# Optimization experiments

Hardware: AMD Instinct MI355X
Metric: run time of the kernel (lower is better)

The kernel has to match this reference:

```python
import math
import jax, jax.numpy as jnp
from jax import lax
import numpy as np


D_MODEL = 2048
BATCH = 8
SEQ = 2048
DEPTH = 2

GRID_W = 64
CTX_LEN = 256
MIX_WIDTH = D_MODEL
ATT_WIDTH = MIX_WIDTH // 2
ATT_V_DIM = 128
ATT_QK_DIM = 64
ATT_HEADS = ATT_WIDTH // ATT_V_DIM
MLSTM_WIDTH = MIX_WIDTH - ATT_WIDTH
MLSTM_V_DIM = 256
MLSTM_QK_DIM = 128
MLSTM_HEADS = MLSTM_WIDTH // MLSTM_V_DIM
MLSTM_CHUNK = 64
CONV_WIDTH = 3
GATE_SOFTCAP = 15.0
ROPE_BASE = 10000.0
Q_BLOCK = 128
EPS = 1e-6

IN_SPLITS = (
    ATT_HEADS * 2 * ATT_QK_DIM,
    ATT_HEADS * 2 * ATT_QK_DIM,
    ATT_WIDTH,
    ATT_WIDTH,
    MLSTM_HEADS * MLSTM_QK_DIM,
    MLSTM_HEADS * MLSTM_QK_DIM,
    MLSTM_WIDTH,
    MLSTM_WIDTH,
    MLSTM_WIDTH,
    4 * MLSTM_HEADS,
)
IN_COLS = sum(IN_SPLITS)


def rms_norm(x, w):
    xf = x.astype(jnp.float32)
    y = xf * lax.rsqrt(jnp.mean(xf * xf, axis=-1, keepdims=True) + EPS)
    return (y * w.astype(jnp.float32)).astype(x.dtype)


def split_cols(p):
    idx = np.cumsum(IN_SPLITS)[:-1].tolist()
    return jnp.split(p, idx, axis=-1)


def axial_rope_tables(n_tokens):
    rows = n_tokens // GRID_W
    row = jnp.repeat(jnp.arange(rows), GRID_W).astype(jnp.float32)
    col = jnp.tile(jnp.arange(GRID_W), rows).astype(jnp.float32)
    n_freq = ATT_QK_DIM // 4
    inv = ROPE_BASE ** (-jnp.arange(n_freq, dtype=jnp.float32) / n_freq)
    ang = jnp.concatenate([row[:, None] * inv, col[:, None] * inv], axis=-1)
    return jnp.cos(ang), jnp.sin(ang)


def apply_rope(x, cos, sin):
    xf = x.astype(jnp.float32)
    x1, x2 = xf[..., 0::2], xf[..., 1::2]
    c = cos[:, None, None, :]
    s = sin[:, None, None, :]
    out = jnp.stack([x1 * c - x2 * s, x1 * s + x2 * c], axis=-1).reshape(x.shape)
    return out.astype(x.dtype)


def diff_softmax_mix(q, k, v, lam):
    s = jnp.einsum('bqhcd,bkhcd->bhcqk', q, k).astype(jnp.float32) * (ATT_QK_DIM ** -0.5)
    p = jax.nn.softmax(s, axis=-1)
    a = p[:, :, 0] - lam * p[:, :, 1]
    return jnp.einsum('bhqk,bkhe->bqhe', a.astype(v.dtype), v)


def diff_attention_branch(lat, ctx, lam_q1, lam_k1, lam_q2, lam_k2, subln_w, layer_idx, need_ctx_out):
    q, k, v, g = lat
    qc, kc, vc, gc = ctx
    B, T = q.shape[:2]
    f32 = jnp.float32
    lam_init = 0.8 - 0.6 * math.exp(-0.3 * layer_idx)
    lam = (jnp.exp(jnp.sum(lam_q1.astype(f32) * lam_k1.astype(f32)))
           - jnp.exp(jnp.sum(lam_q2.astype(f32) * lam_k2.astype(f32))) + lam_init)
    qk_heads = lambda t: t.reshape(t.shape[0], t.shape[1], ATT_HEADS, 2, ATT_QK_DIM)
    v_heads = lambda t: t.reshape(t.shape[0], t.shape[1], ATT_HEADS, ATT_V_DIM)
    cos, sin = axial_rope_tables(T)
    q = apply_rope(qk_heads(q), cos, sin)
    k = apply_rope(qk_heads(k), cos, sin)
    kc, vc = qk_heads(kc), v_heads(vc)
    k_all = jnp.concatenate([kc, k], axis=1)
    v_all = jnp.concatenate([vc, v_heads(v)], axis=1)
    n_blocks = T // Q_BLOCK
    q_blocks = jnp.swapaxes(q.reshape(B, n_blocks, Q_BLOCK, ATT_HEADS, 2, ATT_QK_DIM), 0, 1)
    o = lax.map(lambda qb: diff_softmax_mix(qb, k_all, v_all, lam), q_blocks)
    o = jnp.swapaxes(o, 0, 1).reshape(B, T, ATT_HEADS, ATT_V_DIM)

    def finish(o, gate):
        o = rms_norm(o, subln_w) * (1.0 - lam_init)
        return o.reshape(o.shape[0], o.shape[1], ATT_WIDTH) * jax.nn.silu(gate)

    y = finish(o, g)
    yc = finish(diff_softmax_mix(qk_heads(qc), kc, vc, lam), gc) if need_ctx_out else None
    return y, yc


def short_conv(x, w, b):
    pad = CONV_WIDTH // 2
    T = x.shape[1]
    xp = jnp.pad(x, ((0, 0), (pad, pad), (0, 0)))
    y = b
    for j in range(CONV_WIDTH):
        y = y + w[j] * xp[:, j:j + T]
    return y


def mlstm_chunkwise(q, k, v, ig, lf, state):
    B, H, T, _ = q.shape
    dv = v.shape[-1]
    nc = T // MLSTM_CHUNK

    def chunks(t):
        return jnp.moveaxis(t.reshape(B, H, nc, MLSTM_CHUNK, *t.shape[3:]), 2, 0)

    tril = jnp.tril(jnp.ones((MLSTM_CHUNK, MLSTM_CHUNK), dtype=bool))

    def step(carry, xs):
        C, n, m = carry
        qc, kc, vc, ic, fc = xs
        b = jnp.cumsum(fc, axis=-1)
        logw = jnp.where(tril, b[..., :, None] - b[..., None, :] + ic[..., None, :], -jnp.inf)
        inter = b + m[..., None]
        m_row = jnp.maximum(inter, jnp.max(logw, axis=-1))
        w = jnp.exp(logw - m_row[..., None])
        s = jnp.einsum('bhld,bhsd->bhls', qc, kc) * w
        sc = jnp.exp(inter - m_row)
        numer = sc[..., None] * jnp.einsum('bhld,bhde->bhle', qc, C) + jnp.einsum('bhls,bhse->bhle', s, vc)
        denom = sc * jnp.einsum('bhld,bhd->bhl', qc, n) + jnp.sum(s, axis=-1)
        h = numer / jnp.maximum(jnp.abs(denom), jnp.exp(-m_row))[..., None]
        b_last = b[..., -1]
        g = b_last[..., None] - b + ic
        m_new = jnp.maximum(b_last + m, jnp.max(g, axis=-1))
        wk = jnp.exp(g - m_new[..., None])
        decay = jnp.exp(b_last + m - m_new)
        C_new = decay[..., None, None] * C + jnp.einsum('bhsd,bhse->bhde', wk[..., None] * kc, vc)
        n_new = decay[..., None] * n + jnp.einsum('bhs,bhsd->bhd', wk, kc)
        return (C_new, n_new, m_new), h

    state, h = lax.scan(step, state, (chunks(q), chunks(k), chunks(v), chunks(ig), chunks(lf)))
    h = jnp.moveaxis(h, 0, 2).reshape(B, H, T, dv)
    return h, state


def mlstm_branch(lat, ctx, conv_w, conv_b, i_bias, f_bias, head_norm_w, need_ctx_out):
    f32 = jnp.float32

    def prep(q, k, v, gates):
        qk = jax.nn.silu(short_conv(jnp.concatenate([q, k], axis=-1), conv_w, conv_b))
        q, k = jnp.split(qk, 2, axis=-1)
        B, T = q.shape[:2]
        heads = lambda t, d: t.reshape(B, T, MLSTM_HEADS, d).transpose(0, 2, 1, 3).astype(f32)
        q = heads(q, MLSTM_QK_DIM)
        k = heads(k, MLSTM_QK_DIM) * (MLSTM_QK_DIM ** -0.5)
        v = heads(v, MLSTM_V_DIM)
        gp = gates.astype(f32).reshape(B, T, 2, 2, MLSTM_HEADS)
        cap = lambda t: GATE_SOFTCAP * jnp.tanh(t / GATE_SOFTCAP)
        ig = cap(gp[:, :, 0] + i_bias.astype(f32))
        lf = jax.nn.log_sigmoid(cap(gp[:, :, 1] + f_bias.astype(f32)))
        return q, k, v, ig.transpose(2, 0, 3, 1), lf.transpose(2, 0, 3, 1)

    ql, kl, vl, igl, lfl = prep(lat[0], lat[1], lat[2], lat[5])
    qc, kc, vc, igc, lfc = prep(ctx[0], ctx[1], ctx[2], ctx[5])
    B = ql.shape[0]
    h_lat, h_ctx = [], []
    for d in range(2):
        flip = (lambda t: jnp.flip(t, axis=2)) if d == 1 else (lambda t: t)
        state0 = (jnp.zeros((B, MLSTM_HEADS, MLSTM_QK_DIM, MLSTM_V_DIM), f32),
                  jnp.zeros((B, MLSTM_HEADS, MLSTM_QK_DIM), f32),
                  jnp.zeros((B, MLSTM_HEADS), f32))
        hc, state = mlstm_chunkwise(flip(qc), flip(kc), flip(vc), flip(igc[d]), flip(lfc[d]), state0)
        hl, _ = mlstm_chunkwise(flip(ql), flip(kl), flip(vl), flip(igl[d]), flip(lfl[d]), state)
        h_lat.append(flip(hl))
        h_ctx.append(flip(hc))

    def finish(h, o, g):
        Bh, H, T, dv = h.shape
        h = rms_norm(h.transpose(0, 2, 1, 3), head_norm_w.reshape(H, dv)).reshape(Bh, T, H * dv)
        return h.astype(o.dtype) * jax.nn.sigmoid(o) * jax.nn.silu(g)

    y = finish(h_lat[0] + h_lat[1], lat[3], lat[4])
    yc = finish(h_ctx[0] + h_ctx[1], ctx[3], ctx[4]) if need_ctx_out else None
    return y, yc


def hybrid_layer(x, xc, mod, mod_c, w_in, w_out, norm_pre, norm_post,
                 lam_q1, lam_k1, lam_q2, lam_k2, attn_subln,
                 conv_w, conv_b, i_bias, f_bias, mlstm_norm, layer_idx, need_ctx_out):
    shift, scale, gate = jnp.split(mod, 3, axis=-1)
    shift_c, scale_c, gate_c = jnp.split(mod_c, 3, axis=-1)
    h = rms_norm(x, norm_pre) * (1.0 + scale[:, None]) + shift[:, None]
    hc = rms_norm(xc, norm_pre) * (1.0 + scale_c) + shift_c
    pl = split_cols(h @ w_in)
    pc = split_cols(hc @ w_in)
    ya, yac = diff_attention_branch(pl[:4], pc[:4], lam_q1, lam_k1, lam_q2, lam_k2,
                                    attn_subln, layer_idx, need_ctx_out)
    ym, ymc = mlstm_branch(pl[4:], pc[4:], conv_w, conv_b, i_bias, f_bias, mlstm_norm, need_ctx_out)
    y = jnp.concatenate([ya, ym], axis=-1) @ w_out
    x = x + gate[:, None] * rms_norm(y, norm_post)
    if need_ctx_out:
        yc = jnp.concatenate([yac, ymc], axis=-1) @ w_out
        xc = xc + gate_c * rms_norm(yc, norm_post)
    return x, xc


def setup_inputs(seed: int = 0) -> dict:
    key = jax.random.key(seed)
    ks = jax.random.split(key, 20)
    f32 = jnp.float32
    nrm = lambda k, shape: jax.random.normal(k, shape, dtype=f32)
    return {
        'x': nrm(ks[0], (BATCH, SEQ, D_MODEL)),
        'c': nrm(ks[1], (BATCH, D_MODEL)),
        'ctx': nrm(ks[2], (BATCH, CTX_LEN, D_MODEL)),
        'c_ctx': nrm(ks[3], (D_MODEL,)),
        'w_ada': nrm(ks[4], (DEPTH, D_MODEL, 3 * D_MODEL)) * (0.5 * D_MODEL ** -0.5),
        'b_ada': nrm(ks[5], (DEPTH, 3 * D_MODEL)) * 0.02,
        'norm_pre': 1.0 + 0.05 * nrm(ks[6], (DEPTH, D_MODEL)),
        'norm_post': 1.0 + 0.05 * nrm(ks[7], (DEPTH, D_MODEL)),
        'w_in': nrm(ks[8], (DEPTH, D_MODEL, IN_COLS)) * (D_MODEL ** -0.5),
        'w_out': nrm(ks[9], (DEPTH, MIX_WIDTH, D_MODEL)) * (MIX_WIDTH ** -0.5),
        'lam_q1': 0.1 * nrm(ks[10], (DEPTH, ATT_QK_DIM)),
        'lam_k1': 0.1 * nrm(ks[11], (DEPTH, ATT_QK_DIM)),
        'lam_q2': 0.1 * nrm(ks[12], (DEPTH, ATT_QK_DIM)),
        'lam_k2': 0.1 * nrm(ks[13], (DEPTH, ATT_QK_DIM)),
        'attn_subln': 1.0 + 0.05 * nrm(ks[14], (DEPTH, ATT_V_DIM)),
        'conv_w': nrm(ks[15], (DEPTH, CONV_WIDTH, 2 * MLSTM_HEADS * MLSTM_QK_DIM)) * (CONV_WIDTH ** -0.5),
        'conv_b': 0.02 * nrm(ks[16], (DEPTH, 2 * MLSTM_HEADS * MLSTM_QK_DIM)),
        'i_bias': 0.1 * nrm(ks[17], (DEPTH, 2, MLSTM_HEADS)),
        'f_bias': jnp.linspace(3.0, 6.0, MLSTM_HEADS, dtype=f32) + 0.1 * nrm(ks[18], (DEPTH, 2, MLSTM_HEADS)),
        'mlstm_norm': 1.0 + 0.05 * nrm(ks[19], (DEPTH, MLSTM_WIDTH)),
    }


def reference(x, c, ctx, c_ctx, w_ada, b_ada, norm_pre, norm_post, w_in, w_out,
              lam_q1, lam_k1, lam_q2, lam_k2, attn_subln, conv_w, conv_b,
              i_bias, f_bias, mlstm_norm):
    xc = ctx
    sc = jax.nn.silu(c)
    sc_ctx = jax.nn.silu(c_ctx)
    for l in range(DEPTH):
        mod = sc @ w_ada[l] + b_ada[l]
        mod_c = sc_ctx @ w_ada[l] + b_ada[l]
        x, xc = hybrid_layer(x, xc, mod, mod_c, w_in[l], w_out[l], norm_pre[l], norm_post[l],
                             lam_q1[l], lam_k1[l], lam_q2[l], lam_k2[l], attn_subln[l],
                             conv_w[l], conv_b[l], i_bias[l], f_bias[l], mlstm_norm[l],
                             l, l < DEPTH - 1)
    return x
```

## Files before the change

### kernel.hip

```cpp
#include <hip/hip_runtime.h>
#include <hip/hip_cooperative_groups.h>
#include <stdint.h>
#include <math.h>

#define DEVI __device__ __forceinline__
typedef unsigned short bf16_t;

constexpr int DM = 2048, NBATCH = 8, SEQ = 2048, CTXL = 256;
constexpr int NLAT = NBATCH * SEQ, NCTX = NBATCH * CTXL, NTOK = NLAT + NCTX;
constexpr int INC = 8208, NP = 8192, MODW = 6144;
constexpr int C_QA = 0, C_KA = 1024, C_VA = 2048, C_GA = 3072, C_QB = 4096, C_KB = 4608, C_VB = 5120, C_OB = 6144, C_GB = 7168;
constexpr float EPS = 1e-6f;
constexpr int LDS_PHASE_BYTES = 155648;

constexpr size_t MiB = (size_t)1 << 20;
constexpr size_t WS_CTL = 0, WS_MOD = 1 * MiB, WS_SC = WS_MOD + 512 * 1024, WS_ROPE = 2 * MiB, WS_GATES = 3 * MiB, WS_WOUT = 8 * MiB,
                 WS_WIN = 24 * MiB, WS_XC = 56 * MiB, WS_H = 72 * MiB, WS_HM = 144 * MiB, WS_P = 216 * MiB, WS_END = 504 * MiB;

DEVI int opaque_tid() { int t = threadIdx.x; asm volatile("" : "+v"(t)); return t; }
DEVI float bf2f(bf16_t v) { return __uint_as_float(((unsigned)v) << 16); }
DEVI bf16_t f2bf(float f) { unsigned u = __float_as_uint(f); return (bf16_t)((u + 0x7fffu + ((u >> 16) & 1u)) >> 16); }
DEVI unsigned pk2(float lo, float hi) { return (unsigned)f2bf(lo) | ((unsigned)f2bf(hi) << 16); }
DEVI float row16_sum(float v) {
    v += __builtin_bit_cast(float, __builtin_amdgcn_update_dpp(0, __builtin_bit_cast(int, v), 0xB1, 0xF, 0xF, false));
    v += __builtin_bit_cast(float, __builtin_amdgcn_update_dpp(0, __builtin_bit_cast(int, v), 0x4E, 0xF, 0xF, false));
    v += __builtin_bit_cast(float, __builtin_amdgcn_update_dpp(0, __builtin_bit_cast(int, v), 0x141, 0xF, 0xF, false));
    v += __builtin_bit_cast(float, __builtin_amdgcn_update_dpp(0, __builtin_bit_cast(int, v), 0x140, 0xF, 0xF, false));
    return v;
}
DEVI float rl_f(float v, int l) { return __builtin_bit_cast(float, __builtin_amdgcn_readlane(__builtin_bit_cast(int, v), l)); }
DEVI float wave_sum(float v) { v = row16_sum(v); return (rl_f(v, 0) + rl_f(v, 16)) + (rl_f(v, 32) + rl_f(v, 48)); }
DEVI float half_sum(float v, int hi) { v = row16_sum(v); const float a = rl_f(v, 0) + rl_f(v, 16), b = rl_f(v, 32) + rl_f(v, 48); return hi ? b : a; }
DEVI float silu_f(float x) { return x / (1.f + expf(-x)); }
DEVI float sigmoid_f(float x) { return 1.f / (1.f + expf(-x)); }


DEVI void transpose_item(const float* __restrict__ W, int ldw, int K, int N, bf16_t* __restrict__ WT, float* scr, int item, int lane) {
    const int nblk = N / 32, kb = item / nblk, nb = item % nblk, k0 = 64 * kb, n0 = 32 * nb;
    float tv[32];
#pragma unroll
    for (int i = 0; i < 32; ++i) tv[i] = W[(size_t)(k0 + 2 * i + (lane >> 5)) * ldw + n0 + (lane & 31)];
#pragma unroll
    for (int i = 0; i < 32; ++i) scr[(2 * i + (lane >> 5)) * 33 + (lane & 31)] = tv[i];
    asm volatile("s_waitcnt lgkmcnt(0)" ::: "memory");
    const int c = lane & 7;
#pragma unroll
    for (int j = 0; j < 4; ++j) {
        const int n = (lane >> 3) + 8 * j; const float* s = scr + (8 * c) * 33 + n;
        uint4 o; o.x = pk2(s[0 * 33], s[1 * 33]); o.y = pk2(s[2 * 33], s[3 * 33]); o.z = pk2(s[4 * 33], s[5 * 33]); o.w = pk2(s[6 * 33], s[7 * 33]);
        *(uint4*)(WT + (size_t)(n0 + n) * K + k0 + 8 * c) = o;
    }
    asm volatile("s_waitcnt lgkmcnt(0)" ::: "memory");
}

namespace pg8 {
#define PG8_LAS __attribute__((address_space(3)))
typedef unsigned short bf16_t;
typedef short bf16x8 __attribute__((ext_vector_type(8)));
typedef float f32x4 __attribute__((ext_vector_type(4)));
typedef unsigned u32x4 __attribute__((ext_vector_type(4)));
constexpr int BM = 256, BK = 64, HALF = 128, HTB = HALF * BK * 2  , STAGE_BYTES = 8 * HTB, NXCD = 8, WGM = 8;

__host__ __device__ __forceinline__ int lds_byte(int r, int c) { const int st = (r >> 4) * 2 + (c >> 5), rr = r & 15, cc = c & 31, ob = rr * 64 + cc * 2; return st * 1024 + (ob ^ (((ob >> 9) & 1) << 5)); }
__host__ __device__ __forceinline__ void stage_rc(int b, int& R, int& C) { const int st = b / 1024, sb = b % 1024, swz = sb ^ (((sb >> 9) & 1) << 5); R = (st >> 1) * 16 + swz / 64; C = (st & 1) * 32 + (swz % 64) / 2; }
__host__ __device__ __forceinline__ int perm32(int rho) { const int n = rho >> 4, i = rho & 15; return 8 * (i >> 2) + 4 * n + (i & 3); }

struct Unit { int pm, pn; };
struct Gemm { const bf16_t* A; const bf16_t* Bt; int M, N, K; };

struct StaticOrder {
    int nM, nN, nwg, G, c;
    __host__ __device__ void init(int M, int N, int G_, int c_) { nM = M / BM; nN = N / BM; nwg = nM * nN; G = G_; c = c_; }
// ... 207 lines not shown
#pragma unroll
  for (int r = 0; r < 16; ++r) p1[r] = __builtin_amdgcn_exp2f(p1[r]);
  float ps = 0;
#pragma unroll
  for (int r = 0; r < 16; ++r) ps += p0[r];
#pragma unroll
  for (int r = 0; r < 16; ++r) ps += p1[r];
  { auto rr = __builtin_amdgcn_permlane32_swap(__float_as_uint(ps), __float_as_uint(ps), false, false);
    ps = __uint_as_float(rr[0]) + __uint_as_float(rr[1]); }
  l_reg = l_reg * alpha + ps;
#define PK4(P, BASE, OUT) do { unsigned a0 = cvtpk(P[BASE + 0], P[BASE + 1]), a1 = cvtpk(P[BASE + 2], P[BASE + 3]);   \
    unsigned b0 = cvtpk(P[BASE + 4], P[BASE + 5]), b1 = cvtpk(P[BASE + 6], P[BASE + 7]);                              \
    auto r0 = __builtin_amdgcn_permlane32_swap(a0, b0, false, false); auto r1 = __builtin_amdgcn_permlane32_swap(a1, b1, false, false); \
    u32x4 w = {r0[0], r1[0], r0[1], r1[1]}; OUT = *reinterpret_cast<bf16x8*>(&w); } while (0)
  PK4(p0, 0, pa0); PK4(p0, 8, pa1); PK4(p1, 0, pa2); PK4(p1, 8, pa3);
#undef PK4
}
__device__ __forceinline__ void qkt(f32x16& p0, f32x16& p1, const char* Ks, const bf16x8* qr, const f32x16& negm, int r32, int hi, int sub) {
#pragma unroll
  for (int d0 = 0; d0 < 4; ++d0) { const int cb = (sub * 64 + d0 * 16 + hi * 8) * 2;
    const bf16x8 b0 = *reinterpret_cast<const bf16x8*>(Ks + KSWZ(r32, cb));
    const bf16x8 b1 = *reinterpret_cast<const bf16x8*>(Ks + KSWZ(32 + r32, cb));
    if (d0 == 0) { p0 = __builtin_amdgcn_mfma_f32_32x32x16_bf16(b0, qr[0], negm, 0, 0, 0); p1 = __builtin_amdgcn_mfma_f32_32x32x16_bf16(b1, qr[0], negm, 0, 0, 0); }
    else { p0 = __builtin_amdgcn_mfma_f32_32x32x16_bf16(b0, qr[d0], p0, 0, 0, 0); p1 = __builtin_amdgcn_mfma_f32_32x32x16_bf16(b1, qr[d0], p1, 0, 0, 0); } }
}
__device__ __forceinline__ void qkt_lds(f32x16& p0, f32x16& p1, const char* Ks, const char* qrow  , float mh, int r32, int hi, int sub) {
#pragma unroll
  for (int r = 0; r < 16; ++r) { p0[r] = -mh; p1[r] = -mh; }
#pragma unroll
  for (int d0 = 0; d0 < 4; ++d0) { const int cb = (sub * 64 + d0 * 16 + hi * 8) * 2;
    const bf16x8 qf = *reinterpret_cast<const bf16x8*>(qrow + d0 * 32);
    const bf16x8 b0 = *reinterpret_cast<const bf16x8*>(Ks + KSWZ(r32, cb));
    const bf16x8 b1 = *reinterpret_cast<const bf16x8*>(Ks + KSWZ(32 + r32, cb));
    p0 = __builtin_amdgcn_mfma_f32_32x32x16_bf16(b0, qf, p0, 0, 0, 0);
    p1 = __builtin_amdgcn_mfma_f32_32x32x16_bf16(b1, qf, p1, 0, 0, 0); }
}
__device__ __forceinline__ void partialSM2(f32x16& p0, f32x16& p1, float& mhat, float& alpha) {
  float a = fmaxf(fmaxf(p0[0], p0[1]), p1[0]), b2 = fmaxf(fmaxf(p0[2], p0[3]), p1[1]); a = fmaxf(fmaxf(a, p1[2]), p1[3]);
#pragma unroll
  for (int r = 4; r < 16; r += 4) { a = fmaxf(fmaxf(a, p0[r]), p0[r + 1]); b2 = fmaxf(fmaxf(b2, p0[r + 2]), p0[r + 3]); a = fmaxf(fmaxf(a, p1[r]), p1[r + 1]); b2 = fmaxf(fmaxf(b2, p1[r + 2]), p1[r + 3]); }
  float rm = fmaxf(a, b2);
  { auto rr = __builtin_amdgcn_permlane32_swap(__float_as_uint(rm), __float_as_uint(rm), false, false);
    rm = fmaxf(__uint_as_float(rr[0]), __uint_as_float(rr[1])); }
  alpha = 1.f;
  if (__builtin_expect(__any(rm > THRL), 0)) {
    const float dl = fmaxf(rm, 0.f); mhat += dl;
#pragma unroll
    for (int r = 0; r < 16; ++r) { p0[r] -= dl; p1[r] -= dl; }
    alpha = __builtin_amdgcn_exp2f(-dl);
  }
#pragma unroll
  for (int r = 0; r < 16; ++r) p0[r] = __builtin_amdgcn_exp2f(p0[r]);
}
__device__ __forceinline__ int v_st(int k, int c) { const int kk = (k & ~0xC) | ((k & 4) << 1) | ((k & 8) >> 1); return ((kk >> 3) * 4 + (c >> 5)) * 512 + ((kk & 7) * 32 + (c & 31)) * 2; }
__device__ __forceinline__ int v_rd_base(int lane) { return ((lane & 3) << 3) | (((lane >> 2) & 3) << 6) | (((lane >> 4) & 1) << 5) | (((lane >> 5) & 1) << 8); }
constexpr int v_rd_off(int d0, int ks, int half) { return d0 * 512 + ks * 4096 + half * 2048; }
template <int OFF> __device__ __forceinline__ s16x4 tr_read(int vb) {
  s16x4 r; asm volatile("ds_read_b64_tr_b16 %0, %1 offset:%2" : "=&v"(r) : "v"(vb), "i"(OFF) : "memory"); return r;
}
template <int D0> __device__ __forceinline__ void pv_one(f32x16& od, int vb, bf16x8 pa0, bf16x8 pa1, bf16x8 pa2, bf16x8 pa3) {
  const s16x4 l0 = tr_read<v_rd_off(D0, 0, 0)>(vb), h0 = tr_read<v_rd_off(D0, 0, 1)>(vb), l1 = tr_read<v_rd_off(D0, 1, 0)>(vb), h1 = tr_read<v_rd_off(D0, 1, 1)>(vb);
  const s16x4 l2 = tr_read<v_rd_off(D0, 2, 0)>(vb), h2 = tr_read<v_rd_off(D0, 2, 1)>(vb), l3 = tr_read<v_rd_off(D0, 3, 0)>(vb), h3 = tr_read<v_rd_off(D0, 3, 1)>(vb);
  asm volatile("s_waitcnt lgkmcnt(0)" ::: "memory"); SBAR();
#define PK(L, H) (bf16x8){L[0], L[1], L[2], L[3], H[0], H[1], H[2], H[3]}
  od = __builtin_amdgcn_mfma_f32_32x32x16_bf16(pa0, PK(l0, h0), od, 0, 0, 0);
  od = __builtin_amdgcn_mfma_f32_32x32x16_bf16(pa1, PK(l1, h1), od, 0, 0, 0);
  od = __builtin_amdgcn_mfma_f32_32x32x16_bf16(pa2, PK(l2, h2), od, 0, 0, 0);
  od = __builtin_amdgcn_mfma_f32_32x32x16_bf16(pa3, PK(l3, h3), od, 0, 0, 0);
#undef PK
}
__device__ __forceinline__ void pv_d0(f32x16* o, int vb, bf16x8 pa0, bf16x8 pa1, bf16x8 pa2, bf16x8 pa3) {
  pv_one<0>(o[0], vb, pa0, pa1, pa2, pa3); pv_one<1>(o[1], vb, pa0, pa1, pa2, pa3); pv_one<2>(o[2], vb, pa0, pa1, pa2, pa3); pv_one<3>(o[3], vb, pa0, pa1, pa2, pa3);
}
__device__ __forceinline__ long ktile_row(int b, int t) { return t < 4 ? (long)(NLAT + b * CTXL + 64 * t) : (long)(b * SEQ + 64 * (t - 4)); }

constexpr int QROWS2 = 256, QT_ROWB = 272, QT_OFF = 2 * SHM_V + 2 * SHM_K + NW * 64 * 4, SHM_ATTN2 = QT_OFF + NW * 32 * QT_ROWB;
static_assert(SHM_ATTN2 <= LDS_PHASE_BYTES, "attention LDS map");
__device__ __forceinline__ void attn_unit2(const bf16_t* __restrict__ Pm, bf16_t* __restrict__ Y, long qrow0, int b, int hh, int NT, float lam, float lam_init,
                                           const float* __restrict__ subln, char* lds) {
  const int tid = opaque_tid(), wid = __builtin_amdgcn_readfirstlane(tid >> 6), lane = tid & 63, r32 = lane & 31, hi = lane >> 5;
  char* V_lds = lds; char* K_lds = lds + 2 * SHM_V;
  float* ws = (float*)(lds + 2 * SHM_V + 2 * SHM_K) + wid * 64; float* li_l = ws; float* al_l = ws + 32;
  char* qt = lds + QT_OFF + wid * (32 * QT_ROWB);
  const long wrow0 = qrow0 + wid * QBLK;
#pragma unroll
  for (int c8 = 0; c8 < 8; ++c8) { const int row = c8 * 4 + (lane >> 4), ch = lane & 15;
    *(uint4*)(qt + row * QT_ROWB + ch * 16) = *(const uint4*)(Pm + (wrow0 + row) * NP + C_QA + hh * 128 + ch * 8); }
  float mh0 = 0.f, mh1 = 0.f, l0 = 0.f, l1 = 0.f; f32x16 o0[4] = {}, o1[4] = {};
  const int vb0 = (int)(uintptr_t)V_lds + v_rd_base(lane);
  const unsigned ldsb = (unsigned)(uintptr_t)lds + (unsigned)(wid * 2048);
#define SDMA(t, bb) do { const char* tb_ = (const char*)(Pm + ktile_row(b, (t)) * NP + hh * 128); int ln_ = lane; asm volatile("" : "+v"(ln_)); \
    _Pragma("unroll") for (int i2 = 0; i2 < 2; ++i2) { const int sl = (wid * 2 + i2) * 64 + ln_; \
      const int krow = sl >> 4, kch = (sl & 15) ^ (krow & 7); const int kof = (krow * NP + C_KA + kch * 8) * 2; \
      const int kk = (sl >> 7) * 8 + ((sl & 31) >> 2), vc = ((sl >> 5) & 3) * 32 + (sl & 3) * 8, vk = (kk & ~0xC) | ((kk & 4) << 1) | ((kk & 8) >> 1); const int vof = (vk * NP + C_VA + vc) * 2; \
    __builtin_amdgcn_global_load_lds((const unsigned*)(tb_ + vof), (__attribute__((address_space(3))) unsigned*)(ldsb + (unsigned)((bb) * SHM_V + i2 * 1024)), 16, 0, 0); \
    __builtin_amdgcn_global_load_lds((const unsigned*)(tb_ + kof), (__attribute__((address_space(3))) unsigned*)(ldsb + (unsigned)(2 * SHM_V + (bb) * SHM_K + i2 * 1024)), 16, 0, 0); } } while (0)
#define RESC(o, a) do { if (__any((a) < 1.f)) { if (hi == 0) al_l[r32] = (a); asm volatile("s_waitcnt lgkmcnt(0)" ::: "memory"); \
    _Pragma("unroll") for (int d = 0; d < 4; ++d) _Pragma("unroll") for (int r = 0; r < 16; ++r) o[d][r] *= al_l[crow(r, hi)]; } } while (0)
#define SUBSTEP(SUB, MH, LSUM, OACC, KB, VB) do { \
    f32x16 p0, p1; float al; bf16x8 pa0, pa1, pa2, pa3; \
    qkt_lds(p0, p1, (KB), qt + r32 * QT_ROWB + ((SUB) * 64 + hi * 8) * 2, (MH), r32, hi, (SUB)); \
    partialSM2(p0, p1, (MH), al); \
    RESC(OACC, al); \
    finishSM(p0, p1, al, (LSUM), pa0, pa1, pa2, pa3); SBAR(); \
    pv_d0((OACC), (VB), pa0, pa1, pa2, pa3); SBAR(); } while (0)
  SDMA(0, 0); asm volatile("s_waitcnt vmcnt(0)" ::: "memory"); __syncthreads();
  for (int t = 0; t < NT; ++t) {
    const int cur = t & 1;
    if (t + 1 < NT) SDMA(t + 1, cur ^ 1);
    SBAR();
    SUBSTEP(0, mh0, l0, o0, K_lds + cur * SHM_K, vb0 + cur * SHM_V);
    SUBSTEP(1, mh1, l1, o1, K_lds + cur * SHM_K, vb0 + cur * SHM_V);
    asm volatile("s_waitcnt vmcnt(0)" ::: "memory");
    __syncthreads();
  }
  if (hi == 0) { li_l[r32] = l0; al_l[r32] = l1; } asm volatile("s_waitcnt lgkmcnt(0)" ::: "memory");
#pragma unroll
  for (int c8 = 0; c8 < 8; ++c8) { const int row = c8 * 4 + (lane >> 4), ch = lane & 15;
    *(uint4*)(qt + row * QT_ROWB + ch * 16) = *(const uint4*)(Pm + (wrow0 + row) * NP + C_GA + hh * 128 + ch * 8); }
  float ss[16];
#pragma unroll
  for (int r = 0; r < 16; ++r) { const float ra = __builtin_amdgcn_rcpf(li_l[crow(r, hi)]), rb = lam * __builtin_amdgcn_rcpf(al_l[crow(r, hi)]); float a = 0.f;
#pragma unroll
    for (int d0 = 0; d0 < 4; ++d0) { o0[d0][r] = o0[d0][r] * ra - o1[d0][r] * rb; a += o0[d0][r] * o0[d0][r]; }
    ss[r] = a; }
#pragma unroll
  for (int r = 0; r < 16; ++r) {
    ss[r] = rsqrtf(half_sum(ss[r], hi) * (1.f / 128.f) + EPS) * (1.f - lam_init);
  }
  float sw[4];
#pragma unroll
  for (int d0 = 0; d0 < 4; ++d0) sw[d0] = subln[d0 * 32 + r32];
  asm volatile("s_waitcnt vmcnt(0) lgkmcnt(0)" ::: "memory");
#pragma unroll
  for (int r = 0; r < 16; ++r) { bf16_t* tp = (bf16_t*)(qt + crow(r, hi) * QT_ROWB) + r32;
#pragma unroll
    for (int d0 = 0; d0 < 4; ++d0) { const float g = bf2f(tp[d0 * 32]); tp[d0 * 32] = f2bf(o0[d0][r] * ss[r] * sw[d0] * (g / (1.f + __expf(-g)))); } }
  asm volatile("s_waitcnt lgkmcnt(0)" ::: "memory");
#pragma unroll
  for (int c8 = 0; c8 < 8; ++c8) { const int row = c8 * 4 + (lane >> 4), ch = lane & 15;
    *(uint4*)(Y + (wrow0 + row) * DM + hh * 128 + ch * 8) = *(const uint4*)(qt + row * QT_ROWB + ch * 16); }
  asm volatile("s_waitcnt lgkmcnt(0)" ::: "memory");
#undef SDMA
#undef RESC
#undef SUBSTEP
}
__device__ __forceinline__ void attn_phase(const bf16_t* __restrict__ Pm, bf16_t* __restrict__ Y, const float* lq1, const float* lk1, const float* lq2, const float* lk2,
                                           const float* __restrict__ subln, float lam_init, bool ctx_out, unsigned* qcnt  ,
                                           volatile __attribute__((address_space(3))) unsigned* bcast, char* lds) {
  const int tid = opaque_tid(), lane = tid & 63;
  const float lam = rl_f(expf(wave_sum(lq1[lane] * lk1[lane])) - expf(wave_sum(lq2[lane] * lk2[lane])) + lam_init, 0);
  const int G = gridDim.x, bx = blockIdx.x; const int vcu = (G % 8 == 0) ? (bx % 8) * (G / 8) + bx / 8 : bx;
  const int g0 = (G == 256) ? (vcu >> 5) : (bx & 7);
  const int nun = 64 + (ctx_out ? 8 : 0);
  for (int gi = 0; gi < 8; ++gi) {
    const int g = (g0 + gi) & 7;
    for (;;) {
      if (tid == 0) bcast[0] = __hip_atomic_fetch_add(qcnt + 64 * g, 1u, __ATOMIC_RELAXED, __HIP_MEMORY_SCOPE_AGENT);
      __syncthreads();
      const int u = (int)bcast[0];
      __syncthreads();
      if (u >= nun) break;
      if (u < 64) { const int bh = g * 8 + (u >> 3), qb = u & 7, b = bh >> 3, hh = bh & 7; attn_unit2(Pm, Y, (long)b * SEQ + qb * QROWS2, b, hh, 36, lam, lam_init, subln, lds); }
      else { const int bh = g * 8 + (u - 64), b = bh >> 3, hh = bh & 7; attn_unit2(Pm, Y, (long)NLAT + b * CTXL, b, hh, 4, lam, lam_init, subln, lds); }
    }
  }
}
#undef KSWZ
#undef SBAR
}

namespace mls {
using bf16x8 = __attribute__((ext_vector_type(8))) short;
using s16x4  = __attribute__((ext_vector_type(4))) short;
using f32x4  = __attribute__((ext_vector_type(4))) float;
constexpr int QSTRB = 272, SSTRB = 144;
constexpr int VSTRB = 528;
constexpr int L_Q = 0, L_K = L_Q + 64 * QSTRB, L_V = L_K + 64 * QSTRB, L_S = L_V + 64 * VSTRB, L_CT = L_S + 64 * SSTRB, L_SM = L_CT + 256 * QSTRB, L_END = L_SM + 8192;
static_assert(L_END <= LDS_PHASE_BYTES && (L_K % 16) == 0 && (L_V % 16) == 0 && (L_S % 16) == 0 && (L_CT % 16) == 0 && (L_SM % 16) == 0, "mlstm LDS map");
__device__ __forceinline__ f32x4 mfma16(bf16x8 a, bf16x8 b, f32x4 c) { return __builtin_amdgcn_mfma_f32_16x16x32_bf16(a, b, c, 0, 0, 0); }
struct TrPair { s16x4 lo, hi; };
__device__ __forceinline__ TrPair tr_issue(unsigned addr, int rsb) {
  TrPair t;
  asm volatile("ds_read_b64_tr_b16 %0, %1" : "=&v"(t.lo) : "v"(addr) : "memory");
  asm volatile("ds_read_b64_tr_b16 %0, %1" : "=&v"(t.hi) : "v"(addr + 4u * (unsigned)rsb) : "memory");
  return t;
}
__device__ __forceinline__ bf16x8 tr_pack(const TrPair& t) { return (bf16x8){t.lo[0], t.lo[1], t.lo[2], t.lo[3], t.hi[0], t.hi[1], t.hi[2], t.hi[3]}; }
#define TR_PIN(t) asm volatile("" : "+v"((t).lo), "+v"((t).hi))
__device__ __forceinline__ float wave_scan_incl(float v) {
  v += __builtin_bit_cast(float, __builtin_amdgcn_update_dpp(0, __builtin_bit_cast(int, v), 0x111, 0xF, 0xF, false));
  v += __builtin_bit_cast(float, __builtin_amdgcn_update_dpp(0, __builtin_bit_cast(int, v), 0x112, 0xF, 0xF, false));
  v += __builtin_bit_cast(float, __builtin_amdgcn_update_dpp(0, __builtin_bit_cast(int, v), 0x114, 0xF, 0xF, false));
  v += __builtin_bit_cast(float, __builtin_amdgcn_update_dpp(0, __builtin_bit_cast(int, v), 0x118, 0xF, 0xF, false));
  v += __builtin_bit_cast(float, __builtin_amdgcn_update_dpp(0, __builtin_bit_cast(int, v), 0x142, 0xA, 0xF, false));
  v += __builtin_bit_cast(float, __builtin_amdgcn_update_dpp(0, __builtin_bit_cast(int, v), 0x143, 0xC, 0xF, false));
  return v;
}
// ... 378 lines not shown
    asm volatile("s_waitcnt vmcnt(0)" ::: "memory");
    __syncthreads();
    if (threadIdx.x == 0) {
        unsigned* bar = b.bar;
        __builtin_amdgcn_s_waitcnt(0);
        unsigned nloc = b.st[0], nx = b.st[1];
        if (nloc == 0u) { xcd_barrier_complete(bar, b.x, nloc, nx); b.st[0] = nloc; b.st[1] = nx; }
        const unsigned old = xb_add(&bar[XB_XSUB(b.x)], 1u);
        const unsigned gen = old / nloc;
        if (old + 1u == (gen + 1u) * nloc) {
            __builtin_amdgcn_fence(__ATOMIC_RELEASE, "agent");
            asm volatile("s_waitcnt vmcnt(0)" ::: "memory");
            const unsigned og = xb_add(&bar[XB_TOP], 1u);
            const unsigned tg = og / nx;
            if (og + 1u == (tg + 1u) * nx) xb_add(&bar[XB_TOPGEN], 1u);
            else XB_SPIN(xb_ld(&bar[XB_TOPGEN]) == tg, bar);
            __builtin_amdgcn_fence(__ATOMIC_ACQUIRE, "agent");
            xb_add(&bar[XB_XGEN(b.x)], 1u);
            asm volatile("s_waitcnt vmcnt(0)" ::: "memory");
        } else {
            XB_SPIN(xb_ld(&bar[XB_XGEN(b.x)]) == gen, bar);
            __builtin_amdgcn_fence(__ATOMIC_ACQUIRE, "agent");
            asm volatile("s_waitcnt vmcnt(0)" ::: "memory");
        }
    }
    __syncthreads();
}

namespace cg = cooperative_groups;
#ifndef PROBE_DUP
#define PROBE_DUP 0
#endif
#define DUPN(k) ((PROBE_DUP == (k)) ? 2 : 1)
constexpr int MEGA_LDS = LDS_PHASE_BYTES + 256;
struct MegaArgs { const float* in[20]; float* out; unsigned char* ws; };
DEVI const float* karg_in(int i) { const char* kp = (const char*)__builtin_amdgcn_kernarg_segment_ptr(); asm volatile("" : "+s"(kp)); return *(const float* const*)(kp + 8 * i); }
DEVI unsigned char* karg_ws() { const char* kp = (const char*)__builtin_amdgcn_kernarg_segment_ptr(); asm volatile("" : "+s"(kp)); return *(unsigned char* const*)(kp + 168); }
DEVI float* karg_out() { const char* kp = (const char*)__builtin_amdgcn_kernarg_segment_ptr(); asm volatile("" : "+s"(kp)); return *(float* const*)(kp + 160); }
typedef const __attribute__((address_space(4))) MegaArgs* KArgP;
DEVI KArgP kargs() {
    const unsigned long long p = (unsigned long long)__builtin_amdgcn_kernarg_segment_ptr();
    unsigned lo = (unsigned)p, hi = (unsigned)(p >> 32);
    asm volatile("" : "+s"(lo), "+s"(hi));
    lo = __builtin_amdgcn_readfirstlane(lo); hi = __builtin_amdgcn_readfirstlane(hi);
    return (KArgP)(((unsigned long long)hi << 32) | lo);
}
#define LAS3 __attribute__((address_space(3)))
__global__ __launch_bounds__(512, 2) void mega_fwd(MegaArgs a_unused) {
    (void)a_unused;
    extern __shared__ __attribute__((aligned(16))) unsigned char lds[];
    cg::grid_group grid = cg::this_grid();
    { volatile LAS3 unsigned* MISC = (volatile LAS3 unsigned*)((LAS3 unsigned char*)lds + LDS_PHASE_BYTES);
      if (threadIdx.x < 64) MISC[threadIdx.x] = 0u;
      __syncthreads();
      (void)xcd_barrier_post((unsigned*)(kargs()->ws + WS_CTL) + 4096, MISC + 8); }
#define GRID_BAR() do { XcdBarrier b_; b_.bar = (unsigned*)(kargs()->ws + WS_CTL) + 4096; b_.x = xb_xcc_id(); b_.st = (volatile LAS3 unsigned*)((LAS3 unsigned char*)lds + LDS_PHASE_BYTES) + 8; xcd_barrier(b_); } while (0)
#define PHASE_IDS const int G = gridDim.x; const int tid = opaque_tid(), lane = tid & 63, wave = tid >> 6, gw = blockIdx.x * 8 + wave, ngw = G * 8; (void)tid; (void)lane; (void)gw; (void)ngw; float* scr = (float*)lds + wave * (64 * 33); (void)scr
#define WSP(T, off) ((T*)(A->ws + (off)))

    { PHASE_IDS; KArgP A = kargs();
      const float* w_in = A->in[8]; const float* w_out = A->in[9]; bf16_t* WIN = WSP(bf16_t, WS_WIN); bf16_t* WOUT = WSP(bf16_t, WS_WOUT); float* ROPE = WSP(float, WS_ROPE);
      for (int u = blockIdx.x; u < 192; u += G) mod_unit(u, A->in[1], A->in[3], A->in[4], A->in[5], WSP(float, WS_MOD), (float*)lds);
      for (int i = blockIdx.x * 512 + tid; i < 1024; i += G * 512) { const int pos = i >> 4, f = i & 15; const float inv = powf(10000.f, -(float)f / 16.f); const float ang = (float)pos * inv;
          ROPE[2 * i] = cosf(ang); ROPE[2 * i + 1] = sinf(ang); }
      {
          const bool light = (G == 256) && ((int)blockIdx.x < 192);
          const int nv = (G == 256) ? (light ? 5 : 9) : 1, v0 = (G == 256) ? (light ? gw * 5 : 192 * 8 * 5 + (gw - 192 * 8) * 9) : gw, nvw = (G == 256) ? 12288 : ngw;
          for (int q = 0; q < nv; ++q) {
              const int vw_ = v0 + q;
              for (int it = vw_; it < 12288; it += nvw) {
                  if (it < 8192) transpose_item(w_in, INC, DM, NP, WIN, scr, it, lane);
                  else if (it < 10240) transpose_item(w_out, DM, DM, DM, WOUT, scr, it - 8192, lane);
                  else transpose_item(w_out + (size_t)DM * DM, DM, DM, DM, WOUT + (size_t)DM * DM, scr, it - 10240, lane);
              }
          }
      } }
    grid.sync();
    { KArgP A = kargs();
      norm_phase<false>(A->in[0], A->in[2], nullptr, nullptr, nullptr, nullptr, nullptr, WSP(float, WS_MOD), A->in[6], A->in[8] + NP, WSP(bf16_t, WS_H), WSP(float, WS_GATES), (char*)lds); }
    GRID_BAR();
    for (int l = 0; l < 2; ++l) {
        for (int rep_ = 0; rep_ < DUPN(2); ++rep_)
        { KArgP A = kargs();
          pg8::Gemm g{WSP(bf16_t, WS_H), WSP(bf16_t, WS_WIN), NTOK, NP, DM}; pg8::StaticOrder S; S.init(NTOK, NP, (int)gridDim.x, (int)blockIdx.x); pg8::EpiInProj E{WSP(bf16_t, WS_P), NP, WSP(float, WS_ROPE)};
          pg8::gemm_phase<pg8::EpiInProj, pg8::StaticOrder, true, true>((PG8_LAS unsigned char*)lds, g, S, E); }
        GRID_BAR();
        { KArgP A = kargs(); mls::qkconv_phase(WSP(bf16_t, WS_P), WSP(bf16_t, WS_H), A->in[15] + (size_t)l * 3 * 1024, A->in[16] + l * 1024); }
        GRID_BAR();
        { KArgP A = kargs(); mls::mlstm_phase(WSP(bf16_t, WS_P), WSP(bf16_t, WS_H), WSP(float, WS_GATES), WSP(bf16_t, WS_HM), A->in[17] + l * 8, A->in[18] + l * 8, l == 0, (char*)lds); }
        { KArgP A = kargs(); const float lam_init = l == 0 ? 0.2f : 0.35550906759f;
          att::attn_phase(WSP(bf16_t, WS_P), WSP(bf16_t, WS_H), A->in[10] + l * 64, A->in[11] + l * 64, A->in[12] + l * 64, A->in[13] + l * 64, A->in[14] + l * 128, lam_init, l == 0,
                          WSP(unsigned, WS_CTL) + 8192 + l * 512, (volatile LAS3 unsigned*)((LAS3 unsigned char*)lds + LDS_PHASE_BYTES) + 16, (char*)lds); }
        GRID_BAR();
        { PHASE_IDS; KArgP A = kargs(); const bf16_t* P = WSP(bf16_t, WS_P); const bf16_t* HM = WSP(bf16_t, WS_HM); bf16_t* Y = WSP(bf16_t, WS_H); const float* mn = A->in[19] + l * 1024;
          const int nrows = l == 0 ? NTOK : NLAT; for (int row = gw; row < nrows; row += ngw) finish_row(P, HM, mn, Y, row, lane); }
        GRID_BAR();
        for (int rep_ = 0; rep_ < DUPN(5); ++rep_)
        { KArgP A = kargs(); const int M = l == 0 ? NTOK : NLAT;
          pg8::Gemm g{WSP(bf16_t, WS_H), WSP(bf16_t, WS_WOUT) + (size_t)l * DM * DM, M, DM, DM}; pg8::StaticOrder S; S.init(M, DM, (int)gridDim.x, (int)blockIdx.x); pg8::EpiBf16 E{WSP(bf16_t, WS_HM), DM};
          pg8::gemm_phase<pg8::EpiBf16, pg8::StaticOrder, true, true>((PG8_LAS unsigned char*)lds, g, S, E); }
        if (l == 0) { PHASE_IDS; KArgP A = kargs(); const float* w_in1 = A->in[8] + (size_t)DM * INC; bf16_t* WIN = WSP(bf16_t, WS_WIN);
            const int nbusy = (NTOK / 256) * (DM / 256) - 2 * G;
            if (nbusy >= 0 && nbusy < G) { if ((int)blockIdx.x >= nbusy) transpose_items(w_in1, INC, DM, NP, WIN, scr, ((int)blockIdx.x - nbusy) * 8 + wave, (G - nbusy) * 8, lane); }
            else transpose_items(w_in1, INC, DM, NP, WIN, scr, gw, ngw, lane);
        }
        GRID_BAR();
// ... 35 lines not shown
```

Baseline: 2.674 ms.

## Software-pipeline attention substeps to overlap softmax with QK and PV MFMAs

Restructures the attention inner loop into a skewed pipeline. The QK^T of one query sub-block is issued while the softmax finish and PV of the other sub-block proceed, and the softmax is split into a partial pass (row max, first half exp, packing) and a finish pass. This hides exp/VALU latency behind MFMA work. It also reorders the rescale loop and replaces threadIdx-based tid with a hardware wave-id lookup table in LDS, at the cost of more live registers and a more complex prologue/epilogue.

```diff
diff --git a/kernel.hip b/kernel.hip
--- a/kernel.hip
+++ b/kernel.hip
@@ -4,6 +4,7 @@
 #include <math.h>
 
 #define DEVI __device__ __forceinline__
+constexpr int LDS_PHASE_BYTES = 155648;
 typedef unsigned short bf16_t;
 
 constexpr int DM = 2048, NBATCH = 8, SEQ = 2048, CTXL = 256;
@@ -11,13 +12,17 @@
 constexpr int INC = 8208, NP = 8192, MODW = 6144;
 constexpr int C_QA = 0, C_KA = 1024, C_VA = 2048, C_GA = 3072, C_QB = 4096, C_KB = 4608, C_VB = 5120, C_OB = 6144, C_GB = 7168;
 constexpr float EPS = 1e-6f;
-constexpr int LDS_PHASE_BYTES = 155648;
 
 constexpr size_t MiB = (size_t)1 << 20;
 constexpr size_t WS_CTL = 0, WS_MOD = 1 * MiB, WS_SC = WS_MOD + 512 * 1024, WS_ROPE = 2 * MiB, WS_GATES = 3 * MiB, WS_WOUT = 8 * MiB,
                  WS_WIN = 24 * MiB, WS_XC = 56 * MiB, WS_H = 72 * MiB, WS_HM = 144 * MiB, WS_P = 216 * MiB, WS_END = 504 * MiB;
 
-DEVI int opaque_tid() { int t = threadIdx.x; asm volatile("" : "+v"(t)); return t; }
+DEVI int opaque_tid() {
+    const unsigned hw = (unsigned)__builtin_amdgcn_s_getreg((5 << 11) | 4) & 63u;
+    const unsigned w = *((const volatile __attribute__((address_space(3))) unsigned char*)(LDS_PHASE_BYTES + 128) + hw);
+    int ln; asm volatile("v_mbcnt_lo_u32_b32 %0, -1, 0\n\tv_mbcnt_hi_u32_b32 %0, -1, %0" : "=v"(ln));
+    return (int)(__builtin_amdgcn_readfirstlane(w) << 6) | ln;
+}
 DEVI float bf2f(bf16_t v) { return __uint_as_float(((unsigned)v) << 16); }
 DEVI bf16_t f2bf(float f) { unsigned u = __float_as_uint(f); return (bf16_t)((u + 0x7fffu + ((u >> 16) & 1u)) >> 16); }
 DEVI unsigned pk2(float lo, float hi) { return (unsigned)f2bf(lo) | ((unsigned)f2bf(hi) << 16); }
@@ -331,6 +336,41 @@
 #pragma unroll
   for (int r = 0; r < 16; ++r) p0[r] = __builtin_amdgcn_exp2f(p0[r]);
 }
+#define ATT_PK4(P, BASE, OUT) do { unsigned a0_ = cvtpk(P[BASE + 0], P[BASE + 1]), a1_ = cvtpk(P[BASE + 2], P[BASE + 3]);   \
+    unsigned b0_ = cvtpk(P[BASE + 4], P[BASE + 5]), b1_ = cvtpk(P[BASE + 6], P[BASE + 7]);                              \
+    auto r0_ = __builtin_amdgcn_permlane32_swap(a0_, b0_, false, false); auto r1_ = __builtin_amdgcn_permlane32_swap(a1_, b1_, false, false); \
+    u32x4 w_ = {r0_[0], r1_[0], r0_[1], r1_[1]}; OUT = *reinterpret_cast<bf16x8*>(&w_); } while (0)
+__device__ __forceinline__ void partialSM3(f32x16& p0, f32x16& p1, float& mhat, float& alpha, bf16x8& pa0, bf16x8& pa1, float& ps0) {
+  float a = fmaxf(fmaxf(p0[0], p0[1]), p1[0]), b2 = fmaxf(fmaxf(p0[2], p0[3]), p1[1]); a = fmaxf(fmaxf(a, p1[2]), p1[3]);
+#pragma unroll
+  for (int r = 4; r < 16; r += 4) { a = fmaxf(fmaxf(a, p0[r]), p0[r + 1]); b2 = fmaxf(fmaxf(b2, p0[r + 2]), p0[r + 3]); a = fmaxf(fmaxf(a, p1[r]), p1[r + 1]); b2 = fmaxf(fmaxf(b2, p1[r + 2]), p1[r + 3]); }
+  float rm = fmaxf(a, b2);
+  { auto rr = __builtin_amdgcn_permlane32_swap(__float_as_uint(rm), __float_as_uint(rm), false, false);
+    rm = fmaxf(__uint_as_float(rr[0]), __uint_as_float(rr[1])); }
+  alpha = 1.f;
+  if (__builtin_expect(__any(rm > THRL), 0)) {
+    const float dl = fmaxf(rm, 0.f); mhat += dl;
+#pragma unroll
+    for (int r = 0; r < 16; ++r) { p0[r] -= dl; p1[r] -= dl; }
+    alpha = __builtin_amdgcn_exp2f(-dl);
+  }
+  float s_ = 0.f;
+#pragma unroll
+  for (int r = 0; r < 16; ++r) { p0[r] = __builtin_amdgcn_exp2f(p0[r]); s_ += p0[r]; }
+  ps0 = s_;
+  ATT_PK4(p0, 0, pa0); ATT_PK4(p0, 8, pa1);
+}
+__device__ __forceinline__ void finishSM3(f32x16& p1, float alpha, float ps0, float& l_reg, bf16x8& pa2, bf16x8& pa3) {
+#pragma unroll
+  for (int r = 0; r < 16; ++r) p1[r] = __builtin_amdgcn_exp2f(p1[r]);
+  float ps = ps0;
+#pragma unroll
+  for (int r = 0; r < 16; ++r) ps += p1[r];
+  { auto rr = __builtin_amdgcn_permlane32_swap(__float_as_uint(ps), __float_as_uint(ps), false, false);
+    ps = __uint_as_float(rr[0]) + __uint_as_float(rr[1]); }
+  l_reg = l_reg * alpha + ps;
+  ATT_PK4(p1, 0, pa2); ATT_PK4(p1, 8, pa3);
+}
 __device__ __forceinline__ int v_st(int k, int c) { const int kk = (k & ~0xC) | ((k & 4) << 1) | ((k & 8) >> 1); return ((kk >> 3) * 4 + (c >> 5)) * 512 + ((kk & 7) * 32 + (c & 31)) * 2; }
 __device__ __forceinline__ int v_rd_base(int lane) { return ((lane & 3) << 3) | (((lane >> 2) & 3) << 6) | (((lane >> 4) & 1) << 5) | (((lane >> 5) & 1) << 8); }
 constexpr int v_rd_off(int d0, int ks, int half) { return d0 * 512 + ks * 4096 + half * 2048; }
@@ -375,24 +415,28 @@
     __builtin_amdgcn_global_load_lds((const unsigned*)(tb_ + vof), (__attribute__((address_space(3))) unsigned*)(ldsb + (unsigned)((bb) * SHM_V + i2 * 1024)), 16, 0, 0); \
     __builtin_amdgcn_global_load_lds((const unsigned*)(tb_ + kof), (__attribute__((address_space(3))) unsigned*)(ldsb + (unsigned)(2 * SHM_V + (bb) * SHM_K + i2 * 1024)), 16, 0, 0); } } while (0)
 #define RESC(o, a) do { if (__any((a) < 1.f)) { if (hi == 0) al_l[r32] = (a); asm volatile("s_waitcnt lgkmcnt(0)" ::: "memory"); \
-    _Pragma("unroll") for (int d = 0; d < 4; ++d) _Pragma("unroll") for (int r = 0; r < 16; ++r) o[d][r] *= al_l[crow(r, hi)]; } } while (0)
-#define SUBSTEP(SUB, MH, LSUM, OACC, KB, VB) do { \
-    f32x16 p0, p1; float al; bf16x8 pa0, pa1, pa2, pa3; \
-    qkt_lds(p0, p1, (KB), qt + r32 * QT_ROWB + ((SUB) * 64 + hi * 8) * 2, (MH), r32, hi, (SUB)); \
-    partialSM2(p0, p1, (MH), al); \
-    RESC(OACC, al); \
-    finishSM(p0, p1, al, (LSUM), pa0, pa1, pa2, pa3); SBAR(); \
-    pv_d0((OACC), (VB), pa0, pa1, pa2, pa3); SBAR(); } while (0)
+    _Pragma("unroll") for (int r = 0; r < 16; ++r) { const float f_ = al_l[crow(r, hi)]; _Pragma("unroll") for (int d = 0; d < 4; ++d) o[d][r] *= f_; asm volatile("" ::: "memory"); } } } while (0)
+  f32x16 pA1, pB1; float alA, alB, psA, psB; bf16x8 aA0, aA1, aB0, aB1, pa2, pa3;
+  const char* qA = qt + r32 * QT_ROWB + (hi * 8) * 2; const char* qB = qA + 128;
   SDMA(0, 0); asm volatile("s_waitcnt vmcnt(0)" ::: "memory"); __syncthreads();
-  for (int t = 0; t < NT; ++t) {
-    const int cur = t & 1;
-    if (t + 1 < NT) SDMA(t + 1, cur ^ 1);
-    SBAR();
-    SUBSTEP(0, mh0, l0, o0, K_lds + cur * SHM_K, vb0 + cur * SHM_V);
-    SUBSTEP(1, mh1, l1, o1, K_lds + cur * SHM_K, vb0 + cur * SHM_V);
-    asm volatile("s_waitcnt vmcnt(0)" ::: "memory");
+  { f32x16 t0; SBAR(); qkt_lds(t0, pA1, K_lds, qA, mh0, r32, hi, 0); partialSM3(t0, pA1, mh0, alA, aA0, aA1, psA); SBAR(); }
+  if (1 < NT) SDMA(1, 1);
+  { f32x16 t0; SBAR(); qkt_lds(t0, pB1, K_lds, qB, mh1, r32, hi, 1); finishSM3(pA1, alA, psA, l0, pa2, pa3); SBAR();
+    pv_d0(o0, vb0, aA0, aA1, pa2, pa3); partialSM3(t0, pB1, mh1, alB, aB0, aB1, psB); SBAR(); }
+  asm volatile("s_waitcnt vmcnt(0)" ::: "memory"); __syncthreads();
+  for (int t = 1; t < NT; ++t) {
+    const int cur = t & 1, prev = cur ^ 1;
+    { f32x16 t0; SBAR(); qkt_lds(t0, pA1, K_lds + cur * SHM_K, qA, mh0, r32, hi, 0); RESC(o1, alB); finishSM3(pB1, alB, psB, l1, pa2, pa3); SBAR();
+      pv_d0(o1, vb0 + prev * SHM_V, aB0, aB1, pa2, pa3); partialSM3(t0, pA1, mh0, alA, aA0, aA1, psA); SBAR(); }
     __syncthreads();
+    if (t + 1 < NT) SDMA(t + 1, prev);
+    RESC(o0, alA);
+    { f32x16 t0; SBAR(); qkt_lds(t0, pB1, K_lds + cur * SHM_K, qB, mh1, r32, hi, 1); finishSM3(pA1, alA, psA, l0, pa2, pa3); SBAR();
+      pv_d0(o0, vb0 + cur * SHM_V, aA0, aA1, pa2, pa3); partialSM3(t0, pB1, mh1, alB, aB0, aB1, psB); SBAR(); }
+    asm volatile("s_waitcnt vmcnt(0)" ::: "memory"); __syncthreads();
   }
+  RESC(o1, alB); finishSM3(pB1, alB, psB, l1, pa2, pa3); SBAR();
+  pv_d0(o1, vb0 + ((NT - 1) & 1) * SHM_V, aB0, aB1, pa2, pa3);
   if (hi == 0) { li_l[r32] = l0; al_l[r32] = l1; } asm volatile("s_waitcnt lgkmcnt(0)" ::: "memory");
 #pragma unroll
   for (int c8 = 0; c8 < 8; ++c8) { const int row = c8 * 4 + (lane >> 4), ch = lane & 15;
@@ -422,7 +466,6 @@
   asm volatile("s_waitcnt lgkmcnt(0)" ::: "memory");
 #undef SDMA
 #undef RESC
-#undef SUBSTEP
 }
 __device__ __forceinline__ void attn_phase(const bf16_t* __restrict__ Pm, bf16_t* __restrict__ Y, const float* lq1, const float* lk1, const float* lq2, const float* lk2,
                                            const float* __restrict__ subln, float lam_init, bool ctx_out, unsigned* qcnt  ,
@@ -907,6 +950,8 @@
     cg::grid_group grid = cg::this_grid();
     { volatile LAS3 unsigned* MISC = (volatile LAS3 unsigned*)((LAS3 unsigned char*)lds + LDS_PHASE_BYTES);
       if (threadIdx.x < 64) MISC[threadIdx.x] = 0u;
+      __syncthreads();
+      if ((threadIdx.x & 63) == 0) ((volatile LAS3 unsigned char*)MISC)[128 + ((unsigned)__builtin_amdgcn_s_getreg((5 << 11) | 4) & 63u)] = (unsigned char)(threadIdx.x >> 6);
       __syncthreads();
       (void)xcd_barrier_post((unsigned*)(kargs()->ws + WS_CTL) + 4096, MISC + 8); }
 #define GRID_BAR() do { XcdBarrier b_; b_.bar = (unsigned*)(kargs()->ws + WS_CTL) + 4096; b_.x = xb_xcc_id(); b_.st = (volatile LAS3 unsigned*)((LAS3 unsigned char*)lds + LDS_PHASE_BYTES) + 8; xcd_barrier(b_); } while (0)
```

Result: no change. 2.648 ms (-1.0%).
